# Performance work log

Hardware: AMD Instinct MI355X
Metric: run time of the kernel (lower is better)

## Reference

```python
import jax
import jax.numpy as jnp
from jax import lax
import numpy as np

D_MODEL = 1024
BATCH = 8
SEQ = 4096
DEPTH = 2

GRID_W = 64
CTX_LEN = 256
EPS = 1e-6

NA_HEADS = 8
NA_HEAD_DIM = 64
NA_WIN_R = 8
NA_WIN_C = 16
NA_WIDTH = NA_HEADS * NA_HEAD_DIM

CONV_CH = 256
CONV_WIDTH = 31

GLA_HEADS = 4
GLA_DK = 32
GLA_DV = 64
GLA_GATE_RANK = 16
GLA_TAU = 16.0
GLA_CHUNK = 64
GLA_K = GLA_HEADS * GLA_DK
GLA_V = GLA_HEADS * GLA_DV
ROPE_THETA = 10000.0

MIX_WIDTH = NA_WIDTH + CONV_CH + GLA_V
D_FF = 4 * D_MODEL
IN_SPLITS = (NA_WIDTH, NA_WIDTH, NA_WIDTH, 2 * CONV_CH, GLA_K, GLA_K, GLA_V, GLA_V, GLA_GATE_RANK, GLA_GATE_RANK)
IN_WIDTH = 3 * NA_WIDTH + 2 * CONV_CH + 2 * GLA_K + 2 * GLA_V + 2 * GLA_GATE_RANK


def rms_norm(x, g):
    xf = x.astype(jnp.float32)
    y = xf * lax.rsqrt(jnp.mean(xf * xf, axis=-1, keepdims=True) + EPS)
    return (y * g.astype(jnp.float32)).astype(x.dtype)


def layer_norm(x, g, b):
    xf = x.astype(jnp.float32)
    mu = jnp.mean(xf, axis=-1, keepdims=True)
    var = jnp.mean(jnp.square(xf - mu), axis=-1, keepdims=True)
    y = (xf - mu) * lax.rsqrt(var + EPS)
    return (y * g.astype(jnp.float32) + b.astype(jnp.float32)).astype(x.dtype)


def modulate(h, shift, scale):
    return h * (1.0 + scale) + shift


def split_heads(t, n_heads, head_dim):
    return t.reshape(t.shape[0], t.shape[1], n_heads, head_dim)


def split_columns(u):
    offsets = np.cumsum(IN_SPLITS)[:-1].tolist()
    return jnp.split(u, offsets, axis=-1)


def axial_rope(t):
    n, d = t.shape[1], t.shape[-1]
    half = d // 2
    n_freq = half // 2
    pos = jnp.arange(n)
    inv_freq = ROPE_THETA ** (-jnp.arange(n_freq, dtype=jnp.float32) / n_freq)
    tf = t.astype(jnp.float32)

    def rotate(u, p):
        ang = p.astype(jnp.float32)[:, None] * inv_freq[None, :]
        cos = jnp.cos(ang)[None, :, None, :]
        sin = jnp.sin(ang)[None, :, None, :]
        u1, u2 = u[..., :n_freq], u[..., n_freq:]
        return jnp.concatenate([u1 * cos - u2 * sin, u1 * sin + u2 * cos], axis=-1)

    out = jnp.concatenate([rotate(tf[..., :half], pos // GRID_W), rotate(tf[..., half:], pos % GRID_W)], axis=-1)
    return out.astype(t.dtype)


def neighborhood_attention(q, k, v, k_ctx, v_ctx, rpb, rows):
    b = q.shape[0]
    wr = min(NA_WIN_R, rows)
    n_loc = wr * NA_WIN_C
    qg = q.reshape(b, rows, GRID_W, NA_HEADS, NA_HEAD_DIM)
    kg = k.reshape(b, rows, GRID_W, NA_HEADS, NA_HEAD_DIM)
    vg = v.reshape(b, rows, GRID_W, NA_HEADS, NA_HEAD_DIM)
    cols = jnp.arange(GRID_W)
    col_start = jnp.clip(cols - NA_WIN_C // 2, 0, GRID_W - NA_WIN_C)
    col_idx = col_start[:, None] + jnp.arange(NA_WIN_C)[None, :]
    col_off = col_idx - cols[:, None] + (NA_WIN_C - 1)

    def row_block(r):
        r0 = jnp.clip(r - wr // 2, 0, rows - wr)
        q_r = lax.dynamic_index_in_dim(qg, r, axis=1, keepdims=False)
        k_win = lax.dynamic_slice_in_dim(kg, r0, wr, axis=1)[:, :, col_idx]
        v_win = lax.dynamic_slice_in_dim(vg, r0, wr, axis=1)[:, :, col_idx]
        row_off = r0 + jnp.arange(wr) - r + (NA_WIN_R - 1)
        bias = rpb[:, row_off[:, None, None], col_off[None, :, :]]
        bias = jnp.transpose(bias, (0, 2, 1, 3))[None].astype(jnp.float32)
        s_loc = jnp.einsum('bqhd,brqchd->bhqrc', q_r, k_win).astype(jnp.float32) + bias
        s_ctx = jnp.einsum('bqhd,blhd->bhql', q_r, k_ctx).astype(jnp.float32)
        s = jnp.concatenate([s_loc.reshape(b, NA_HEADS, GRID_W, n_loc), s_ctx], axis=-1)
        p = jax.nn.softmax(s, axis=-1).astype(v.dtype)
        p_loc = p[..., :n_loc].reshape(b, NA_HEADS, GRID_W, wr, NA_WIN_C)
        return (jnp.einsum('bhqrc,brqchd->bqhd', p_loc, v_win)
                + jnp.einsum('bhql,blhd->bqhd', p[..., n_loc:], v_ctx))

    o = lax.map(row_block, jnp.arange(rows))
    return jnp.transpose(o, (1, 0, 2, 3, 4)).reshape(b, rows * GRID_W, NA_WIDTH)


def context_attention(q, k, v):
    s = jnp.einsum('blhd,bmhd->bhlm', q, k).astype(jnp.float32)
    p = jax.nn.softmax(s, axis=-1).astype(v.dtype)
    o = jnp.einsum('bhlm,bmhd->blhd', p, v)
    return o.reshape(o.shape[0], o.shape[1], NA_WIDTH)


def conv_module(u, conv_w, conv_b, ln_g, ln_b, pw_w, pw_b):
    a, g = jnp.split(u, 2, axis=-1)
    h = a * jax.nn.sigmoid(g)
    h = lax.conv_general_dilated(
        h, conv_w[:, None, :].astype(h.dtype), window_strides=(1,),
        padding=[(CONV_WIDTH // 2, CONV_WIDTH // 2)],
        dimension_numbers=('NWC', 'WIO', 'NWC'), feature_group_count=CONV_CH) + conv_b
    h = jax.nn.silu(layer_norm(h, ln_g, ln_b))
    return h @ pw_w + pw_b


def gla_log_decay(z, w, b):
    a = (z @ w + b).astype(jnp.float32)
    return (jax.nn.log_sigmoid(a) / GLA_TAU).reshape(z.shape[0], z.shape[1], GLA_HEADS, GLA_DK)


def gla_chunked_scan(q, k, v, log_a, s0):
    b, n = q.shape[0], q.shape[1]
    n_chunks = n // GLA_CHUNK

    def to_chunks(t):
        t = t.astype(jnp.float32).reshape(b, n_chunks, GLA_CHUNK, t.shape[2], t.shape[3])
        return jnp.transpose(t, (1, 0, 3, 2, 4))

    mask = jnp.tril(jnp.ones((GLA_CHUNK, GLA_CHUNK), dtype=bool))[:, :, None]

    def step(state, inp):
        q_c, k_c, v_c, la_c = inp
        cum = jnp.cumsum(la_c, axis=2)
        rel = jnp.exp(jnp.where(mask, cum[:, :, :, None, :] - cum[:, :, None, :, :], -jnp.inf))
        att = jnp.einsum('bhtd,bhsd,bhtsd->bhts', q_c, k_c, rel)
        out = (jnp.einsum('bhts,bhsv->bhtv', att, v_c)
               + jnp.einsum('bhtd,bhdv->bhtv', q_c * jnp.exp(cum), state))
        last = cum[:, :, -1:, :]
        state = (jnp.exp(last[:, :, 0, :])[..., None] * state
                 + jnp.einsum('bhsd,bhsv->bhdv', k_c * jnp.exp(last - cum), v_c))
        return state, out

    state, out = lax.scan(step, s0, (to_chunks(q), to_chunks(k), to_chunks(v), to_chunks(log_a)))
    out = jnp.transpose(out, (1, 0, 3, 2, 4)).reshape(b, n, GLA_HEADS, GLA_DV)
    return out.astype(v.dtype), state


def gla_bidirectional(q, k, v, la_fwd, la_bwd, s_fwd0, s_bwd0):
    o_f, s_f = gla_chunked_scan(q, k, v, la_fwd, s_fwd0)
    o_b, s_b = gla_chunked_scan(q[:, ::-1], k[:, ::-1], v[:, ::-1], la_bwd[:, ::-1], s_bwd0)
    return o_f + o_b[:, ::-1], s_f, s_b


def gla_output(o, r, g):
    o = rms_norm(o, g)
    return o.reshape(o.shape[0], o.shape[1], GLA_V).astype(r.dtype) * jax.nn.silu(r)


def squared_relu_mlp(h, w1, w2):
    return jnp.square(jax.nn.relu(h @ w1)) @ w2


def hybrid_layer(x, xc, c, c_ctx, p, rows, need_ctx_out):
    b = x.shape[0]
    mod = jax.nn.silu(c) @ p['w_ada'] + p['b_ada']
    mod_c = jax.nn.silu(c_ctx) @ p['w_ada'] + p['b_ada']
    sh_a, sc_a, g_a, sh_m, sc_m, g_m = jnp.split(mod[:, None, :], 6, axis=-1)
    sh_ac, sc_ac, g_ac, sh_mc, sc_mc, g_mc = jnp.split(mod_c, 6, axis=-1)

    h = modulate(rms_norm(x, p['norm1_g']), sh_a, sc_a)
    hc = modulate(rms_norm(xc, p['norm1_g']), sh_ac, sc_ac)
    qa, ka, va, ub, qg, kg, vg, rg, zf, zb = split_columns(h @ p['w_in'])
    qac, kac, vac, ubc, qgc, kgc, vgc, rgc, zfc, zbc = split_columns(hc @ p['w_in'])

    na_scale = NA_HEAD_DIM ** -0.5
    k_ctx = rms_norm(split_heads(kac, NA_HEADS, NA_HEAD_DIM), p['na_k_g'])
    v_ctx = split_heads(vac, NA_HEADS, NA_HEAD_DIM)
    o_a = neighborhood_attention(
        rms_norm(split_heads(qa, NA_HEADS, NA_HEAD_DIM), p['na_q_g']) * na_scale,
        rms_norm(split_heads(ka, NA_HEADS, NA_HEAD_DIM), p['na_k_g']),
        split_heads(va, NA_HEADS, NA_HEAD_DIM), k_ctx, v_ctx, p['na_rpb'], rows)

    o_b = conv_module(ub, p['conv_w'], p['conv_b'], p['conv_ln_g'], p['conv_ln_b'], p['conv_pw_w'], p['conv_pw_b'])

    gla_scale = GLA_DK ** -0.5
    zero_state = jnp.zeros((b, GLA_HEADS, GLA_DK, GLA_DV), jnp.float32)
    o_gc, s_f, s_b = gla_bidirectional(
        split_heads(qgc, GLA_HEADS, GLA_DK) * gla_scale, split_heads(kgc, GLA_HEADS, GLA_DK),
        split_heads(vgc, GLA_HEADS, GLA_DV),
        gla_log_decay(zfc, p['gla_gw_f'], p['gla_gb_f']), gla_log_decay(zbc, p['gla_gw_b'], p['gla_gb_b']),
        zero_state, zero_state)
    o_g, _, _ = gla_bidirectional(
        axial_rope(split_heads(qg, GLA_HEADS, GLA_DK)) * gla_scale, axial_rope(split_heads(kg, GLA_HEADS, GLA_DK)),
        split_heads(vg, GLA_HEADS, GLA_DV),
        gla_log_decay(zf, p['gla_gw_f'], p['gla_gb_f']), gla_log_decay(zb, p['gla_gw_b'], p['gla_gb_b']),
        s_f, s_b)
    o_c = gla_output(o_g, rg, p['gla_out_g'])

    x = x + g_a * (jnp.concatenate([o_a, o_b, o_c], axis=-1) @ p['w_out'])
    x = x + g_m * squared_relu_mlp(modulate(rms_norm(x, p['norm2_g']), sh_m, sc_m), p['w_mlp_in'], p['w_mlp_out'])
    if not need_ctx_out:
        return x, None

    o_ac = context_attention(rms_norm(split_heads(qac, NA_HEADS, NA_HEAD_DIM), p['na_q_g']) * na_scale, k_ctx, v_ctx)
    o_bc = conv_module(ubc, p['conv_w'], p['conv_b'], p['conv_ln_g'], p['conv_ln_b'], p['conv_pw_w'], p['conv_pw_b'])
    o_cc = gla_output(o_gc, rgc, p['gla_out_g'])
    xc = xc + g_ac * (jnp.concatenate([o_ac, o_bc, o_cc], axis=-1) @ p['w_out'])
    xc = xc + g_mc * squared_relu_mlp(modulate(rms_norm(xc, p['norm2_g']), sh_mc, sc_mc), p['w_mlp_in'], p['w_mlp_out'])
    return x, xc


def setup_inputs(seed: int = 0) -> dict:
    key = jax.random.key(seed)
    ks = jax.random.split(key, 32)
    D = D_MODEL

    def nrm(k, shape, s):
        return jax.random.normal(k, shape, jnp.float32) * s

    return {
        'x': nrm(ks[0], (BATCH, SEQ, D), 1.0),
        'c': nrm(ks[1], (BATCH, D), 1.0),
        'ctx': nrm(ks[2], (BATCH, CTX_LEN, D), 1.0),
        'c_ctx': nrm(ks[3], (D,), 1.0),
        'w_ada': nrm(ks[4], (DEPTH, D, 6 * D), D ** -0.5),
        'b_ada': nrm(ks[5], (DEPTH, 6 * D), 0.02),
        'norm1_g': 1.0 + nrm(ks[6], (DEPTH, D), 0.02),
        'w_in': nrm(ks[7], (DEPTH, D, IN_WIDTH), D ** -0.5),
# ... rest of the reference not shown
```

## Files before the change

### kernel.hip

```cpp
#include <hip/hip_runtime.h>
#include <hip/hip_cooperative_groups.h>
#include <cstdio>
namespace cg = cooperative_groups;

#ifndef MK_ONE_LAUNCH
#define MK_ONE_LAUNCH 1
#endif

#define LAS __attribute__((address_space(3)))
typedef unsigned short bf16_t;
typedef short bf16x8 __attribute__((ext_vector_type(8)));
typedef float f32x4 __attribute__((ext_vector_type(4)));
typedef float f32x2 __attribute__((ext_vector_type(2)));
typedef unsigned u32x4 __attribute__((ext_vector_type(4)));
typedef unsigned u32x2 __attribute__((ext_vector_type(2)));

constexpr int DM = 1024, NBATCH = 8, SEQ = 4096, CTXL = 256, DEPTH = 2;
constexpr int NLAT = NBATCH * SEQ, NCTX = NBATCH * CTXL, MTOT = NLAT + NCTX;
constexpr int NIN = 3072, DFF = 4096, INW = 2848;
constexpr int C_QA = 0, C_KA = 512, C_VA = 1024, C_UA = 1536, C_UG = 1792, C_QG = 2048, C_KG = 2176, C_VG = 2304, C_RG = 2560, C_GF = 2816, C_GB = 2944;
constexpr float EPS = 1e-6f;
constexpr int NCHUNK = 68;
constexpr int NGU = NBATCH * NCHUNK * 4;

// ... 457 lines not shown
        }
    }
}

__device__ __forceinline__ void stage_ctx(Frame& F, const bf16_t* ctx0, int h, int l) {
    LAS bf16_t* VTC = (LAS bf16_t*)(F.lds + NA_VTC); LAS float* RKC = (LAS float*)(F.lds + NA_RKC);
    if (F.tid < 64) ((LAS float*)(F.lds + NA_GQ))[F.tid] = F.IN(8)[l * 64 + F.tid] * F.IN(9)[l * 64 + F.tid] * (0.125f * 1.4426950408889634f);
#pragma unroll
    for (int it = 0; it < 4; ++it) {
        const int item = it * 512 + F.tid, key = item >> 3, dg = item & 7;
        const bf16x8 v = *(const bf16x8*)(ctx0 + (size_t)key * NIN + C_VA + h * 64 + dg * 8);
        const bf16x8 kk = *(const bf16x8*)(ctx0 + (size_t)key * NIN + C_KA + h * 64 + dg * 8);
        const int kx = key ^ (dg << 3);
#pragma unroll
        for (int i = 0; i < 8; ++i) VTC[(dg * 8 + i) * VTC_STRIDE + kx] = (bf16_t)v[i];
        *(LAS bf16x8*)(F.lds + NA_KC + ((((key >> 4) * 2 + (dg >> 2)) * 64) + (dg & 3) * 16 + (key & 15)) * 16) = kk;
        float ss = sumsq8(kk); ss += SHX(ss, 1); ss += SHX(ss, 2); ss += SHX(ss, 4);
        if (dg == 0) RKC[key] = rsqrtf(ss * (1.0f / 64.0f) + EPS);
    }
}

__device__ __forceinline__ void na_store(Frame& F, int h, int qrow0, const f32x4 (&o)[4], float inv) {
    const int fr = F.lane & 15, fq = F.lane >> 4;
    bf16_t* op = F.MIX + (size_t)(qrow0 + fr) * DM + h * 64 + 4 * fq;
#pragma unroll
    for (int nb = 0; nb < 4; ++nb) { const f32x4 r = o[nb] * inv; u32x2 w; w.x = cvt_pk_bf16(r[0], r[1]); w.y = cvt_pk_bf16(r[2], r[3]); *(u32x2*)(op + nb * 16) = w; }
}

__device__ __forceinline__ void na_band(Frame& F, int l, int unit, bool stage_shared) {
    const int qb = F.wave & 3, half = F.wave >> 2;
    const int b = unit >> 6, h = (unit >> 3) & 7, R = (unit & 7) * 8;
    LAS bf16_t* VTL = (LAS bf16_t*)(F.lds + NA_VTL); LAS bf16_t* VTC = (LAS bf16_t*)(F.lds + NA_VTC); LAS float* RKL = (LAS float*)(F.lds + NA_RKL);
    const bf16_t* lat = F.U + (size_t)(b * SEQ) * NIN; const bf16_t* ctx0 = F.U + (size_t)(NLAT + b * CTXL) * NIN;
    const int skey = F.tid >> 3, sdg = F.tid & 7, skx = skey ^ (sdg << 3);
    const bf16_t* vsrc = lat + (size_t)skey * NIN + C_VA + h * 64 + sdg * 8;
    const bf16_t* ksrc = lat + (size_t)skey * NIN + C_KA + h * 64 + sdg * 8;
#define NA_R0(r_) ((r_) - 4 < 0 ? 0 : ((r_) - 4 > 56 ? 56 : (r_) - 4))
    int hi = NA_R0(R + 1) + 7;
    {
        for (int krow = NA_R0(R); krow <= hi; ++krow) { const bf16x8 v = *(const bf16x8*)(vsrc + (size_t)krow * 64 * NIN), kk = *(const bf16x8*)(ksrc + (size_t)krow * 64 * NIN);
            LAS bf16_t* dst = VTL + (sdg * 8) * VTL_STRIDE + (krow % NSLOT) * 64 + skx;
#pragma unroll
            for (int i = 0; i < 8; ++i) dst[i * VTL_STRIDE] = (bf16_t)v[i];
            float ss = sumsq8(kk); ss += SHX(ss, 1); ss += SHX(ss, 2); ss += SHX(ss, 4);
            if (sdg == 0) RKL[(krow % NSLOT) * 64 + skey] = rsqrtf(ss * (1.0f / 64.0f) + EPS); }
        if (stage_shared) stage_ctx(F, ctx0, h, l);
        LAS float* rpb = (LAS float*)(F.lds + NA_RPB); const float* src = F.IN(10) + ((size_t)l * 8 + h) * 465; if (stage_shared && F.tid < 480) { const int rr_ = F.tid >> 5, cc_ = F.tid & 31; rpb[F.tid] = cc_ < 31 ? src[rr_ * 31 + cc_] * 1.4426950408889634f : -1e30f; }
    }
    __syncthreads();
    int kc0 = 16 * qb - 8; kc0 = kc0 < 0 ? 0 : (kc0 > 32 ? 32 : kc0);
    for (int it2 = 0; it2 < 4; ++it2) {
        asm volatile("" : "+v"(F.lane)); const bf16_t* ctxp = ctx0; asm volatile("" : "+s"(ctxp));
        const int rA = R + 2 * it2, r = rA + half, r0 = NA_R0(r);
        int newhi = it2 < 3 ? NA_R0(rA + 3) + 7 : hi; newhi = newhi > 63 ? 63 : newhi;
        const int nnew = newhi - hi;
        bf16x8 pv0 = (bf16x8){0, 0, 0, 0, 0, 0, 0, 0}, pv1 = pv0, pk0 = pv0, pk1 = pv0;
        if (nnew > 0) { pv0 = *(const bf16x8*)(vsrc + (size_t)(hi + 1) * 64 * NIN); pk0 = *(const bf16x8*)(ksrc + (size_t)(hi + 1) * 64 * NIN); }
        if (nnew > 1) { pv1 = *(const bf16x8*)(vsrc + (size_t)(hi + 2) * 64 * NIN); pk1 = *(const bf16x8*)(ksrc + (size_t)(hi + 2) * 64 * NIN); }
        const int fr = F.lane & 15;
        const int qrow0 = b * SEQ + r * 64 + 16 * qb;
        bf16x8 qf[2];
        na_qfrag(F, h, F.U + (size_t)(qrow0 + fr) * NIN, qf);
        f32x4 oacc[4]; float mrun = -1e30f, lrun = 0.f;
#pragma unroll
        for (int nb = 0; nb < 4; ++nb) oacc[nb] = (f32x4){0.f, 0.f, 0.f, 0.f};
#pragma unroll 1
        for (int ph2 = 0; ph2 < 2; ++ph2) {
            asm volatile("" : "+v"(F.lane) :: "memory");
            f32x4 o[4]; float m1, l1;
            if (ph2 == 0) na_wave<false>(F, h, qf, ctxp, qb, 0, 0, VTC, VTC_STRIDE, 0, o, m1, l1);
            else {
                if (nnew > 0) { const int slot = (hi + 1) % NSLOT; LAS bf16_t* dst = VTL + (sdg * 8) * VTL_STRIDE + slot * 64 + skx;
#pragma unroll
                    for (int i = 0; i < 8; ++i) dst[i * VTL_STRIDE] = (bf16_t)pv0[i];
                    float ss = sumsq8(pk0); ss += SHX(ss, 1); ss += SHX(ss, 2); ss += SHX(ss, 4);
                    if (sdg == 0) RKL[slot * 64 + skey] = rsqrtf(ss * (1.0f / 64.0f) + EPS); }
                if (nnew > 1) { const int slot = (hi + 2) % NSLOT; LAS bf16_t* dst = VTL + (sdg * 8) * VTL_STRIDE + slot * 64 + skx;
#pragma unroll
                    for (int i = 0; i < 8; ++i) dst[i * VTL_STRIDE] = (bf16_t)pv1[i];
                    float ss = sumsq8(pk1); ss += SHX(ss, 1); ss += SHX(ss, 2); ss += SHX(ss, 4);
                    if (sdg == 0) RKL[slot * 64 + skey] = rsqrtf(ss * (1.0f / 64.0f) + EPS); }
                na_wave<true>(F, h, qf, lat + (size_t)(r0 * 64 + kc0) * NIN, qb, kc0, r0 - r + 7, VTL, VTL_STRIDE, r0, o, m1, l1);
            }
            const float M = fmaxf(mrun, m1), a1 = __builtin_amdgcn_exp2f(mrun - M), a2 = __builtin_amdgcn_exp2f(m1 - M);
#pragma unroll
            for (int nb = 0; nb < 4; ++nb) oacc[nb] = oacc[nb] * a1 + o[nb] * a2;
            lrun = lrun * a1 + l1 * a2; mrun = M;
        }
        na_store(F, h, qrow0, oacc, 1.0f / lrun);
        hi = newhi;
        __syncthreads();
    }
#undef NA_R0
}

__device__ __forceinline__ void na_ctx_unit(Frame& F, int l, int u2) {
    const int fr = F.lane & 15;
    const int b = u2 >> 4, qblk = (u2 >> 3) & 1, h = u2 & 7;
    LAS bf16_t* VTC = (LAS bf16_t*)(F.lds + NA_VTC);
    const bf16_t* ctx0 = F.U + (size_t)(NLAT + b * CTXL) * NIN;
    stage_ctx(F, ctx0, h, l);
    __syncthreads();
    const int qrow0 = NLAT + b * CTXL + qblk * 128 + 16 * F.wave;
    bf16x8 qf[2];
    na_qfrag(F, h, F.U + (size_t)(qrow0 + fr) * NIN, qf);
    f32x4 o[4]; float m1, l1;
    na_wave<false>(F, h, qf, ctx0, 0, 0, 0, VTC, VTC_STRIDE, 0, o, m1, l1);
    na_store(F, h, qrow0, o, 1.0f / l1);
    __syncthreads();
}

constexpr int CV_G = 0, CV_ACT = 65536, CV_END = 96256;
static_assert(CV_ACT + 64 * 264 * 2 <= LDS_BYTES, "conv lds");
__device__ __forceinline__ void conv_unit(Frame& F, int l, int unit) {
    const int fr = F.lane & 15, fq = F.lane >> 4;
    int row0, seq0, seqn;
    if (unit < 512) { row0 = unit * 64; seq0 = (unit >> 6) * SEQ; seqn = SEQ; } else { const int u2 = unit - 512; row0 = NLAT + u2 * 64; seq0 = NLAT + (u2 >> 2) * CTXL; seqn = CTXL; }
    LAS float* G = (LAS float*)(F.lds + CV_G);
    for (int item = F.tid; item < 94 * 32; item += 512) {
        const int i = item >> 5, c8 = (item & 31) * 8; const int row = row0 - 15 + i;
        f32x4 g0 = (f32x4){0.f, 0.f, 0.f, 0.f}, g1 = g0;
        if (row >= seq0 && row < seq0 + seqn) {
            const bf16x8 a = *(const bf16x8*)(F.U + (size_t)row * NIN + C_UA + c8), g = *(const bf16x8*)(F.U + (size_t)row * NIN + C_UG + c8);
#pragma unroll
            for (int e = 0; e < 4; ++e) { g0[e] = bf2f((bf16_t)a[e]) * sigmoidf_(bf2f((bf16_t)g[e])); g1[e] = bf2f((bf16_t)a[4 + e]) * sigmoidf_(bf2f((bf16_t)g[4 + e])); }
        }
        *(LAS f32x4*)(G + i * 256 + c8) = g0; *(LAS f32x4*)(G + i * 256 + c8 + 4) = g1;
    }
    __syncthreads();
    const int ch = F.tid & 255, tg = F.tid >> 8;
    float acc[32];
    {
        float w[31];
        const float* cw = F.IN(11) + (size_t)l * 31 * 256 + ch;
#pragma unroll
        for (int j = 0; j < 31; ++j) w[j] = cw[j * 256];
        const float cb = F.IN(12)[l * 256 + ch];
#pragma unroll
        for (int tb = 0; tb < 4; ++tb) {
            float xr[38];
#pragma unroll
            for (int i = 0; i < 38; ++i) xr[i] = G[(tg * 32 + tb * 8 + i) * 256 + ch];
#pragma unroll
            for (int o = 0; o < 8; ++o) { float a = cb;
#pragma unroll
                for (int j = 0; j < 31; ++j) a += w[j] * xr[o + j];
                acc[tb * 8 + o] = a; }
        }
    }
    __syncthreads();
#pragma unroll
    for (int t = 0; t < 32; ++t) G[(tg * 32 + t) * 256 + ch] = acc[t];
    __syncthreads();
    LAS bf16_t* ACT = (LAS bf16_t*)(F.lds + CV_ACT);
    {
        const f32x4 lg = *(const f32x4*)(F.IN(13) + l * 256 + F.lane * 4), lb = *(const f32x4*)(F.IN(14) + l * 256 + F.lane * 4);
#pragma unroll
        for (int tt = 0; tt < 8; ++tt) { const int t = F.wave * 8 + tt;
            const f32x4 v = *(const LAS f32x4*)(G + t * 256 + F.lane * 4);
            float s = v[0] + v[1] + v[2] + v[3];
#pragma unroll
            for (int o = 1; o < 64; o <<= 1) s += SHX(s, o);
            const float mu = s * (1.0f / 256.0f);
            const f32x4 dv = v - mu; float q = dv[0] * dv[0] + dv[1] * dv[1] + dv[2] * dv[2] + dv[3] * dv[3];
#pragma unroll
            for (int o = 1; o < 64; o <<= 1) q += SHX(q, o);
            const float rs = rsqrtf(q * (1.0f / 256.0f) + EPS);
            float y[4];
#pragma unroll
            for (int e = 0; e < 4; ++e) y[e] = siluf_(dv[e] * rs * lg[e] + lb[e]);
            u32x2 w; w.x = cvt_pk_bf16(y[0], y[1]); w.y = cvt_pk_bf16(y[2], y[3]);
            *(LAS u32x2*)(ACT + t * 264 + F.lane * 4) = w; }
    }
    __syncthreads();
    f32x4 o[4][2];
#pragma unroll
    for (int mb = 0; mb < 4; ++mb) { o[mb][0] = (f32x4){0.f, 0.f, 0.f, 0.f}; o[mb][1] = o[mb][0]; }
    const bf16_t* wp = F.Wpw + (size_t)l * 65536 + (size_t)(F.wave * 32 + fr) * 256 + 8 * fq;
#pragma unroll
    for (int ks = 0; ks < 8; ++ks) {
        const bf16x8 b0 = *(const bf16x8*)(wp + ks * 32), b1 = *(const bf16x8*)(wp + 16 * 256 + ks * 32);
#pragma unroll
        for (int mb = 0; mb < 4; ++mb) { const bf16x8 a = *(const LAS bf16x8*)(ACT + (mb * 16 + fr) * 264 + ks * 32 + 8 * fq);
            o[mb][0] = mfma16(b0, a, o[mb][0]); o[mb][1] = mfma16(b1, a, o[mb][1]); }
    }
#pragma unroll
    for (int nn = 0; nn < 2; ++nn) { const int n = F.wave * 32 + nn * 16 + 4 * fq; const f32x4 pb = *(const f32x4*)(F.IN(16) + l * 256 + n);
#pragma unroll
        for (int mb = 0; mb < 4; ++mb) { const f32x4 r = o[mb][nn] + pb; u32x2 w; w.x = cvt_pk_bf16(r[0], r[1]); w.y = cvt_pk_bf16(r[2], r[3]);
            *(u32x2*)(F.MIX + (size_t)(row0 + mb * 16 + fr) * DM + 512 + n) = w; } }
    __syncthreads();
}

struct GlaLd { bf16x8 af, ab, qo, qp, ko, kp, v0, v1; };
__device__ __forceinline__ void gla_unit_decode(int unit, int& b, int& cc, int& h, int& row0);
__device__ __forceinline__ void gla_load(Frame& F, int pair, GlaLd& g) {
    const int slot = F.wave >> 2, w4 = F.wave & 3, t4 = F.tid & 255;
    int b, cc, h, row0; gla_unit_decode(pair * 2 + slot, b, cc, h, row0);
    const bf16_t* rp = F.U + (size_t)(row0 + F.lane) * NIN;
    g.af = *(const bf16x8*)(rp + C_GF + h * 32 + 8 * w4); g.ab = *(const bf16x8*)(rp + C_GB + h * 32 + 8 * w4);
    g.qo = *(const bf16x8*)(rp + C_QG + h * 32 + 8 * w4); g.qp = *(const bf16x8*)(rp + C_QG + h * 32 + 8 * (w4 ^ 1));
    g.ko = *(const bf16x8*)(rp + C_KG + h * 32 + 8 * w4); g.kp = *(const bf16x8*)(rp + C_KG + h * 32 + 8 * (w4 ^ 1));
    g.v0 = *(const bf16x8*)(F.U + (size_t)(row0 + (t4 >> 3)) * NIN + C_VG + h * 64 + (t4 & 7) * 8);
    g.v1 = *(const bf16x8*)(F.U + (size_t)(row0 + 32 + (t4 >> 3)) * NIN + C_VG + h * 64 + (t4 & 7) * 8);
}
__device__ __forceinline__ void gla_prep(Frame& F, const GlaLd& g, int l, int b, int cc, int h, int row0, int w4, float (&qF)[8], float (&kF)[8], float (&qB)[8], float (&kB)[8], float (&totF)[8], float (&totB)[8]) {
    const int lane = F.lane;
    const bf16x8 af = g.af, ab = g.ab, qo = g.qo, qp = g.qp, ko = g.ko, kp = g.kp;
    const float* gbf = F.IN(18) + l * 128 + h * 32 + 8 * w4; const float* gbb = F.IN(20) + l * 128 + h * 32 + 8 * w4;
    const bool isctx = cc < 4;
    const int p = (w4 < 2) ? (cc - 4) : lane;
    const float qscale = 0.17677669529663687f;
#pragma unroll
    for (int i = 0; i < 8; ++i) {
        const float laf = logsigmoidf_(bf2f((bf16_t)af[i]) + gbf[i]) * (1.0f / 16.0f), lab = logsigmoidf_(bf2f((bf16_t)ab[i]) + gbb[i]) * (1.0f / 16.0f);
        const float cf = wave_scan_incl(laf), pb = wave_scan_incl(lab);
        totF[i] = __int_as_float(__builtin_amdgcn_readlane(__float_as_int(cf), 63)); totB[i] = __int_as_float(__builtin_amdgcn_readlane(__float_as_int(pb), 63));
        const float cb = totB[i] - pb + lab;
        float q = bf2f((bf16_t)qo[i]), k = bf2f((bf16_t)ko[i]);
        if (!isctx) {
            const float cs = F.rope[p * 8 + i], sn = F.rope[512 + p * 8 + i];
            const float q2 = bf2f((bf16_t)qp[i]), k2 = bf2f((bf16_t)kp[i]);
            if (w4 & 1) { q = q2 * sn + q * cs; k = k2 * sn + k * cs; } else { q = q * cs - q2 * sn; k = k * cs - k2 * sn; }
        }
        q *= qscale;
        const float ef = __expf(cf), eb = __expf(cb);
        qF[i] = q * ef; kF[i] = k * __expf(-cf); qB[i] = q * eb; kB[i] = k * __expf(-cb);
    }
}
__device__ __forceinline__ void gla_unit_decode(int unit, int& b, int& cc, int& h, int& row0) {
    h = unit & 3; const int t = unit >> 2; cc = t % NCHUNK; b = t / NCHUNK;
    row0 = cc < 4 ? NLAT + b * CTXL + cc * 64 : b * SEQ + (cc - 4) * 64;
}
__device__ __forceinline__ void gla_stage_vt(const GlaLd& g, LAS bf16_t* VT, int t4) {
    const int s = t4 >> 3, dg = t4 & 7;
#pragma unroll
    for (int i = 0; i < 8; ++i) { VT[(dg * 8 + i) * 72 + s] = (bf16_t)g.v0[i]; VT[(dg * 8 + i) * 72 + 32 + s] = (bf16_t)g.v1[i]; }
}

constexpr int GL_SLOT = 18432 + 256;
__device__ __forceinline__ void gla_local_pair(Frame& F, int l, int pair, const GlaLd& g) {
    const int fr = F.lane & 15, fq = F.lane >> 4;
    const int slot = F.wave >> 2, w4 = F.wave & 3, t4 = F.tid & 255;
    const int unit = pair * 2 + slot; int b, cc, h, row0; gla_unit_decode(unit, b, cc, h, row0);
    LAS unsigned char* sb = F.lds + slot * GL_SLOT;
    LAS bf16_t* KT[2] = {(LAS bf16_t*)sb, (LAS bf16_t*)(sb + 4608)}; LAS bf16_t* VT = (LAS bf16_t*)(sb + 9216); LAS float* TOT = (LAS float*)(sb + 18432);
    {
        float qF[8], kF[8], qB[8], kB[8], totF[8], totB[8];
        gla_prep(F, g, l, b, cc, h, row0, w4, qF, kF, qB, kB, totF, totB);
#pragma unroll
        for (int i = 0; i < 8; ++i) { KT[0][(8 * w4 + i) * 72 + F.lane] = f2bf(kF[i]); KT[1][(8 * w4 + i) * 72 + F.lane] = f2bf(kB[i]); }
        {
            bf16_t* gq = F.GQK + (size_t)unit * 8192 + F.lane * 32 + 8 * w4; u32x4 w;
            w.x = cvt_pk_bf16(qF[0], qF[1]); w.y = cvt_pk_bf16(qF[2], qF[3]); w.z = cvt_pk_bf16(qF[4], qF[5]); w.w = cvt_pk_bf16(qF[6], qF[7]); *(u32x4*)(gq) = w;
            w.x = cvt_pk_bf16(kF[0], kF[1]); w.y = cvt_pk_bf16(kF[2], kF[3]); w.z = cvt_pk_bf16(kF[4], kF[5]); w.w = cvt_pk_bf16(kF[6], kF[7]); *(u32x4*)(gq + 2048) = w;
            w.x = cvt_pk_bf16(qB[0], qB[1]); w.y = cvt_pk_bf16(qB[2], qB[3]); w.z = cvt_pk_bf16(qB[4], qB[5]); w.w = cvt_pk_bf16(qB[6], qB[7]); *(u32x4*)(gq + 4096) = w;
            w.x = cvt_pk_bf16(kB[0], kB[1]); w.y = cvt_pk_bf16(kB[2], kB[3]); w.z = cvt_pk_bf16(kB[4], kB[5]); w.w = cvt_pk_bf16(kB[6], kB[7]); *(u32x4*)(gq + 6144) = w;
        }
        if (F.lane == 0) {
#pragma unroll
            for (int i = 0; i < 8; ++i) { TOT[8 * w4 + i] = totF[i]; TOT[32 + 8 * w4 + i] = totB[i];
                F.dec[(size_t)(unit * 2 + 0) * 32 + 8 * w4 + i] = __expf(totF[i]); F.dec[(size_t)(unit * 2 + 1) * 32 + 8 * w4 + i] = __expf(totB[i]); } }
    }
    gla_stage_vt(g, VT, t4);
    __syncthreads();
    {
#pragma unroll
        for (int it2 = 0; it2 < 2; ++it2) { const int item = it2 * 256 + t4, dv = item >> 3, s8 = (item & 7) * 8;
            *(u32x4*)(F.GVT + (size_t)unit * 4096 + dv * 64 + s8) = *(const LAS u32x4*)(VT + dv * 72 + s8); }
    }
    const int dir = w4 >> 1, mb = w4 & 1;
    f32x4 acc[4];
#pragma unroll
    for (int nb = 0; nb < 4; ++nb) acc[nb] = (f32x4){0.f, 0.f, 0.f, 0.f};
#pragma unroll
    for (int ks = 0; ks < 2; ++ks) { const bf16x8 a = *(const LAS bf16x8*)(KT[dir] + (mb * 16 + fr) * 72 + ks * 32 + 8 * fq);
#pragma unroll
        for (int nb = 0; nb < 4; ++nb) { const bf16x8 vb = *(const LAS bf16x8*)(VT + (nb * 16 + fr) * 72 + ks * 32 + 8 * fq); acc[nb] = mfma16(a, vb, acc[nb]); } }
    f32x4 sc4;
#pragma unroll
    for (int j = 0; j < 4; ++j) sc4[j] = __expf(TOT[dir * 32 + mb * 16 + 4 * fq + j]);
#pragma unroll
    for (int nb = 0; nb < 4; ++nb) *(f32x4*)(F.dST + (size_t)(unit * 2 + dir) * 2048 + (nb * 16 + fr) * 32 + mb * 16 + 4 * fq) = acc[nb] * sc4;
    __syncthreads();
}

__device__ void phase_gla_scan(Frame& F) {
    for (int e = F.bid * 512 + F.tid; e < NBATCH * 4 * 2 * 2048; e += F.G * 512) {
        const int inner = e & 2047, dir = (e >> 11) & 1, h = (e >> 12) & 3, b = e >> 14, d = inner & 31;
        float S = 0.f;
#pragma unroll 4
        for (int step = 0; step < NCHUNK; ++step) {
            const int cc = dir == 0 ? step : (step < 4 ? 3 - step : 71 - step);
            const int unit = (b * NCHUNK + cc) * 4 + h; const size_t idx = (size_t)(unit * 2 + dir) * 2048 + inner;
            F.SinT[idx] = f2bf(S);
            S = F.dec[(size_t)(unit * 2 + dir) * 32 + d] * S + F.dST[idx];
        }
    }
}

__device__ __forceinline__ void gla_out_wave(Frame& F, int l, int unit, int tb) {
    const int fr = F.lane & 15, fq = F.lane >> 4;
    int b, cc, h, row0; gla_unit_decode(unit, b, cc, h, row0);
    const bf16_t* gq = F.GQK + (size_t)unit * 8192; const bf16_t* gv = F.GVT + (size_t)unit * 4096;
    bf16x8 qa2[2], kb2[2][4], sb2[2][4];
    union VFrag { bf16x8 v; u32x2 h2[2]; } vb2[2][4];
#pragma unroll
    for (int dir = 0; dir < 2; ++dir) {
        qa2[dir] = *(const bf16x8*)(gq + dir * 4096 + (tb * 16 + fr) * 32 + 8 * fq);
#pragma unroll
        for (int sbk = 0; sbk < 4; ++sbk) { const bool valid = dir == 0 ? (sbk <= tb) : (sbk >= tb);
            kb2[dir][sbk] = valid ? *(const bf16x8*)(gq + dir * 4096 + 2048 + (sbk * 16 + fr) * 32 + 8 * fq) : (bf16x8){0, 0, 0, 0, 0, 0, 0, 0}; }
#pragma unroll
        for (int nb = 0; nb < 4; ++nb) sb2[dir][nb] = *(const bf16x8*)(F.SinT + (size_t)(unit * 2 + dir) * 2048 + (nb * 16 + fr) * 32 + 8 * fq);
    }
#pragma unroll
    for (int ks = 0; ks < 2; ++ks)
#pragma unroll
        for (int nb = 0; nb < 4; ++nb) { vb2[ks][nb].h2[0] = *(const u32x2*)(gv + (nb * 16 + fr) * 64 + ks * 32 + 4 * fq); vb2[ks][nb].h2[1] = *(const u32x2*)(gv + (nb * 16 + fr) * 64 + ks * 32 + 16 + 4 * fq); }
    u32x2 rw4[4]; f32x4 og4[4];
    const size_t orow = (size_t)(row0 + tb * 16 + fr);
#pragma unroll
    for (int nb = 0; nb < 4; ++nb) { rw4[nb] = *(const u32x2*)(F.U + orow * NIN + C_RG + h * 64 + nb * 16 + 4 * fq); og4[nb] = *(const f32x4*)(F.IN(21) + l * 64 + nb * 16 + 4 * fq); }
    f32x4 o[4];
#pragma unroll
    for (int nb = 0; nb < 4; ++nb) o[nb] = (f32x4){0.f, 0.f, 0.f, 0.f};
#pragma unroll
    for (int dir = 0; dir < 2; ++dir) {
        const bf16x8 qa = qa2[dir];
        f32x4 at[4];
#pragma unroll
        for (int sbk = 0; sbk < 4; ++sbk) {
            const bool valid = dir == 0 ? (sbk <= tb) : (sbk >= tb);
            at[sbk] = (f32x4){0.f, 0.f, 0.f, 0.f};
            if (valid) at[sbk] = mfma16(kb2[dir][sbk], qa, at[sbk]);
            if (sbk == tb) {
#pragma unroll
                for (int j = 0; j < 4; ++j) { const bool keep = dir == 0 ? (4 * fq + j <= fr) : (4 * fq + j >= fr); at[sbk][j] = keep ? at[sbk][j] : 0.f; } }
        }
#pragma unroll
        for (int ks = 0; ks < 2; ++ks) {
            union { bf16x8 v; unsigned u[4]; } pb;
            pb.u[0] = cvt_pk_bf16(at[2 * ks][0], at[2 * ks][1]); pb.u[1] = cvt_pk_bf16(at[2 * ks][2], at[2 * ks][3]);
            pb.u[2] = cvt_pk_bf16(at[2 * ks + 1][0], at[2 * ks + 1][1]); pb.u[3] = cvt_pk_bf16(at[2 * ks + 1][2], at[2 * ks + 1][3]);
#pragma unroll
            for (int nb = 0; nb < 4; ++nb) o[nb] = mfma16(vb2[ks][nb].v, pb.v, o[nb]); }
#pragma unroll
        for (int nb = 0; nb < 4; ++nb) o[nb] = mfma16(sb2[dir][nb], qa, o[nb]);
    }
    {
        float ss = 0.f;
#pragma unroll
        for (int nb = 0; nb < 4; ++nb) ss += o[nb][0] * o[nb][0] + o[nb][1] * o[nb][1] + o[nb][2] * o[nb][2] + o[nb][3] * o[nb][3];
        ss += SHX(ss, 16); ss += SHX(ss, 32);
        const float rinv = rsqrtf(ss * (1.0f / 64.0f) + EPS);
        const size_t row = (size_t)(row0 + tb * 16 + fr);
#pragma unroll
        for (int nb = 0; nb < 4; ++nb) { const int dv = nb * 16 + 4 * fq;
            const u32x2 rw = rw4[nb]; const f32x4 og = og4[nb];
            const float r0_ = __uint_as_float(rw.x << 16), r1_ = __uint_as_float(rw.x & 0xffff0000u), r2_ = __uint_as_float(rw.y << 16), r3_ = __uint_as_float(rw.y & 0xffff0000u);
            u32x2 w; w.x = cvt_pk_bf16(o[nb][0] * rinv * og[0] * siluf_(r0_), o[nb][1] * rinv * og[1] * siluf_(r1_));
            w.y = cvt_pk_bf16(o[nb][2] * rinv * og[2] * siluf_(r2_), o[nb][3] * rinv * og[3] * siluf_(r3_));
            *(u32x2*)(F.MIX + row * DM + 768 + h * 64 + dv) = w; }
    }
}

__device__ void phase_mixers(Frame& F, int l) {
    const int n_na = 512 + (l == 0 ? 128 : 0), n_cv = 512 + (l == 0 ? 32 : 0), n_gl = NGU / 2;
    for (int it = F.bid; it < n_na + n_cv; it += F.G) {
        frame_refresh(F);
        if (it < n_na) {
            if (it < 512) {
                const int wb = it & 255, second = it >> 8, rest = wb >> 3;
                na_band(F, l, ((wb & 7) << 6) | ((rest >> 2) << 3) | ((rest & 3) * 2 + second), second == 0 || F.G != 256);
            } else na_ctx_unit(F, l, it - 512); }
        else conv_unit(F, l, it - n_na);
    }
    const int base = n_na + n_cv;
    int it = base + ((F.bid - base % F.G) + F.G) % F.G;
    frame_refresh(F);
    GlaLd cur;
    if (it < base + n_gl) gla_load(F, it - base, cur);
    for (; it < base + n_gl; it += F.G) {
        frame_refresh(F);
        GlaLd nxt = cur;
        if (it + F.G < base + n_gl) gla_load(F, it + F.G - base, nxt);
        gla_local_pair(F, l, it - base, cur);
        cur = nxt;
    }
}
__device__ void phase_gla_out(Frame& F, int l) {
    for (int it = F.bid * 8 + F.wave; it < NGU * 4; it += F.G * 8) gla_out_wave(F, l, it >> 2, it & 3);
}

#define XB_TMO      128
#define XB_XCNT(j)  (256  + 64 * (j))
#define XB_XSUB(j)  (1280 + 64 * (j))
#define XB_XGEN(j)  (2304 + 64 * (j))
#define XB_TOP      3328
#define XB_TOPGEN   3392
#define XCD_BAR_WORDS 3456
#define XB_SPIN_CAP (1u << 23)
__device__ __forceinline__ unsigned xb_ld(unsigned* p)              { return __hip_atomic_load(p, __ATOMIC_RELAXED, __HIP_MEMORY_SCOPE_AGENT); }
__device__ __forceinline__ unsigned xb_add(unsigned* p, unsigned v) { return __hip_atomic_fetch_add(p, v, __ATOMIC_RELAXED, __HIP_MEMORY_SCOPE_AGENT); }
__device__ __forceinline__ unsigned xb_xcc_id() { return (unsigned)__builtin_amdgcn_s_getreg((3 << 11) | 20) & 0xFu; }
#define XB_SPIN(cond, bar) do { unsigned _sp = 0; while (cond) { __builtin_amdgcn_s_sleep(1); \
    if ((++_sp & 255u) == 0u) { if (xb_ld(&(bar)[XB_TMO])) break; if (_sp > XB_SPIN_CAP) { atomicAdd(&(bar)[XB_TMO], 1u); break; } } } } while (0)
struct XcdBarrier { unsigned* bar; unsigned x; volatile LAS unsigned* st; };
__device__ __forceinline__ XcdBarrier xcd_barrier_post(unsigned* bar, volatile LAS unsigned* st) {
    XcdBarrier b; b.bar = bar; b.x = xb_xcc_id(); b.st = st;
    if (threadIdx.x == 0) (void)xb_add(&bar[XB_XCNT(b.x)], 1u);
    return b;
}
__device__ __forceinline__ void xcd_barrier_complete(unsigned* bar, unsigned x, unsigned& nloc, unsigned& nx) {
    const unsigned G = gridDim.x * gridDim.y * gridDim.z;
    unsigned sum, cnt, mine, sp = 0u;
    for (;;) {
        sum = 0u; cnt = 0u; mine = 0u;
#pragma unroll
        for (unsigned j = 0; j < 16; ++j) { const unsigned c = xb_ld(&bar[XB_XCNT(j)]); sum += c; cnt += (c > 0u) ? 1u : 0u; mine = (j == x) ? c : mine; }
        if (sum == G) break;
        __builtin_amdgcn_s_sleep(1);
        if ((++sp & 255u) == 0u) { if (xb_ld(&bar[XB_TMO])) break; if (sp > XB_SPIN_CAP) { atomicAdd(&bar[XB_TMO], 1u); break; } }
    }
    nloc = mine > 0u ? mine : 1u; nx = cnt > 0u ? cnt : 1u;
}
__device__ __forceinline__ void xcd_barrier(const XcdBarrier& b, const bool t0) {
    asm volatile("s_waitcnt vmcnt(0)" ::: "memory");
    __syncthreads();
    if (t0) {
        unsigned* bar = b.bar;
        __builtin_amdgcn_s_waitcnt(0);
        unsigned nloc = b.st[0], nx = b.st[1];
        if (nloc == 0u) { xcd_barrier_complete(bar, b.x, nloc, nx); b.st[0] = nloc; b.st[1] = nx; }
        const unsigned old = xb_add(&bar[XB_XSUB(b.x)], 1u);
        const unsigned gen = old / nloc;
        if (old + 1u == (gen + 1u) * nloc) {
            __builtin_amdgcn_fence(__ATOMIC_RELEASE, "agent");
            asm volatile("s_waitcnt vmcnt(0)" ::: "memory");
            const unsigned og = xb_add(&bar[XB_TOP], 1u);
            const unsigned tg = og / nx;
            if (og + 1u == (tg + 1u) * nx) xb_add(&bar[XB_TOPGEN], 1u);
            else XB_SPIN(xb_ld(&bar[XB_TOPGEN]) == tg, bar);
            __builtin_amdgcn_fence(__ATOMIC_ACQUIRE, "agent");
            xb_add(&bar[XB_XGEN(b.x)], 1u);
            asm volatile("s_waitcnt vmcnt(0)" ::: "memory");
        } else {
            XB_SPIN(xb_ld(&bar[XB_XGEN(b.x)]) == gen, bar);
            __builtin_amdgcn_fence(__ATOMIC_ACQUIRE, "agent");
            asm volatile("s_waitcnt vmcnt(0)" ::: "memory");
        }
    }
    __syncthreads();
}

constexpr int N_PHASES = 1 + 9 * DEPTH;

__device__ __forceinline__ void run_phase(Frame& F, int ph) {
#ifndef PH_MASK
#define PH_MASK 0x3ff
#endif
    if (ph == 0) { if (PH_MASK & 1) phase_setup(F); return; }
    const int l = (ph - 1) / 9, s = (ph - 1) % 9;
    const float* modl = F.mod + (size_t)l * 9 * 6144;
    const float* xlat = l == 0 ? F.IN(0) : F.out;
    const float* xctx = l == 0 ? F.IN(2) : F.XC;
    const int Mfull = l == 0 ? MTOT : NLAT;
    pg8::StaticOrder S;
    switch (s) {
    case 0: if (PH_MASK & 2) phase_prep(F, xlat, xctx, modl, 0, 1024, F.IN(6) + l * DM, MTOT, l == 0 ? 0 : 8); break;
    case 1: if (PH_MASK & 4) { pg8::Gemm g{F.H, F.WtIn + (size_t)l * NIN * DM, MTOT, NIN, DM}; S.init(MTOT, NIN, F.G, F.bid, DM); pg8::EpiBf16<0> E{F.U, NIN}; pg8::gemm_phase(F.lds, F.tid, g, S, E); } break;
    case 2: if (PH_MASK & 8) phase_mixers(F, l); break;
    case 3: if (PH_MASK & 16) phase_gla_scan(F); break;
    case 4: if (PH_MASK & 32) phase_gla_out(F, l); break;
    case 5: if (PH_MASK & 64) { pg8::Gemm g{F.MIX, F.WtOut + (size_t)l * DM * DM, Mfull, DM, DM}; S.init(NLAT, DM, F.G, F.bid, DM); if (l == 0) S.add_split(32, 4); pg8::EpiResid E{xlat, xctx, F.out, F.XC, modl, 2048, F.dST}; pg8::gemm_phase(F.lds, F.tid, g, S, E); } break;
    case 6: if (PH_MASK & 128) phase_prep(F, F.out, l == 0 ? xctx : F.XC, modl, 3072, 4096, F.IN(23) + l * DM, Mfull, l == 0 ? 4 : 0); break;
    case 7: if (PH_MASK & 256) { pg8::Gemm g{F.H, F.Wt1 + (size_t)l * DFF * DM, Mfull, DFF, DM}; S.init(Mfull, DFF, F.G, F.bid, DM); pg8::EpiBf16<1> E{F.HID, DFF}; pg8::gemm_phase(F.lds, F.tid, g, S, E); } break;
    case 8: if (PH_MASK & 512) { pg8::Gemm g{F.HID, F.Wt2 + (size_t)l * DM * DFF, Mfull, DM, DFF}; S.init(NLAT, DM, F.G, F.bid, DFF); if (l == 0) S.add_split(32, 8); pg8::EpiResid E{F.out, F.XC, F.out, F.XC, modl, 5120, F.dST}; pg8::gemm_phase(F.lds, F.tid, g, S, E); } break;
    }
}

__global__ void __launch_bounds__(512, 2) mk_fwd(Args args) {
    extern __shared__ __attribute__((aligned(16))) unsigned char lds_raw[];
    const int wave0 = __builtin_amdgcn_readfirstlane((int)threadIdx.x >> 6);
    volatile LAS unsigned* bst = (volatile LAS unsigned*)((LAS unsigned char*)lds_raw + LDS_BYTES - 16);
    if (threadIdx.x == 0) { bst[0] = 0u; bst[1] = 0u; }
    __syncthreads();
    XcdBarrier xbar; xbar.bar = (unsigned*)(args.ws + WS_BAR); xbar.x = 0; xbar.st = bst;
    if (args.ph_hi - args.ph_lo > 1) xbar = xcd_barrier_post((unsigned*)(args.ws + WS_BAR), bst);
    for (int step = args.ph_lo; step < args.ph_hi; ++step) {
        int ph = step;
#ifdef PROBE_KIND
        { const int P = PROBE_KIND == 9 ? 0 : 1 + PROBE_KIND, Q = PROBE_KIND == 9 ? 1000 : 10 + PROBE_KIND; ph = step - (step > P ? 1 : 0) - (step > Q + 1 ? 1 : 0); }
#endif
        if (step > args.ph_lo) { if (args.ph_hi < 0) cg::this_grid().sync();
            else { unsigned on2 = ~0u; asm volatile("" : "+s"(on2)); xcd_barrier(xbar, wave0 == 0 && __builtin_amdgcn_mbcnt_hi(on2, __builtin_amdgcn_mbcnt_lo(on2, 0u)) == 0u); } }
        Frame F;
        unsigned ones = ~0u; int w0 = wave0; asm volatile("" : "+s"(ones), "+s"(w0));
        int tid = w0 * 64 + (int)__builtin_amdgcn_mbcnt_hi(ones, __builtin_amdgcn_mbcnt_lo(ones, 0u)); asm volatile("" : "+v"(tid));
        int bid = blockIdx.x, G = gridDim.x; asm volatile("" : "+s"(bid), "+s"(G));
        unsigned char* ws = args.ws; float* out = args.out; asm volatile("" : "+s"(ws), "+s"(out));
        const __attribute__((address_space(4))) fptr_t* kp = (const __attribute__((address_space(4))) fptr_t*)__builtin_amdgcn_kernarg_segment_ptr(); asm volatile("" : "+s"(kp));
        { LAS unsigned char* lb = (LAS unsigned char*)lds_raw; asm volatile("" : "+s"(lb)); F.lds = lb; }
        F.tid = tid; F.lane = tid & 63; F.wave = __builtin_amdgcn_readfirstlane(tid >> 6); F.G = G; F.bid = bid;
        F.inp = kp; F.out = out; F.ws = ws;
        frame_derive(F);
        run_phase(F, ph);
    }
}

extern "C" void kernel_launch(void* const* d_in, const int* in_sizes, int n_in, void* d_out, int out_size, void* d_ws, size_t ws_size, hipStream_t stream) {
    static int grid = 0;
    if (grid == 0) {
        if (n_in != 26 || ws_size < WS_END) { fprintf(stderr, "kernel_launch: unexpected n_in %d or ws_size %zu (< %zu)\n", n_in, ws_size, (size_t)WS_END); grid = -1; return; }
        int dev = 0, cus = 0, per_cu = 0;
        hipGetDevice(&dev); hipDeviceGetAttribute(&cus, hipDeviceAttributeMultiprocessorCount, dev);
        if (hipFuncSetAttribute((const void*)mk_fwd, hipFuncAttributeMaxDynamicSharedMemorySize, LDS_BYTES) != hipSuccess) { fprintf(stderr, "kernel_launch: hipFuncSetAttribute failed\n"); grid = -1; return; }
        if (hipOccupancyMaxActiveBlocksPerMultiprocessor(&per_cu, (const void*)mk_fwd, 512, LDS_BYTES) != hipSuccess || per_cu < 1) { fprintf(stderr, "kernel_launch: occupancy query %d\n", per_cu); per_cu = 1; }
        (void)hipGetLastError();
        grid = cus;
    }
    if (grid < 0) return;
    Args a{};
    for (int i = 0; i < 26; ++i) a.in[i] = (const float*)d_in[i];
    a.out = (float*)d_out; a.ws = (unsigned char*)d_ws;
#if MK_ONE_LAUNCH
    if (hipMemsetAsync((char*)d_ws + WS_BAR, 0, 16384, stream) != hipSuccess) { fprintf(stderr, "kernel_launch: memset failed\n"); return; }
#ifdef PROBE_KIND
    a.ph_lo = 0; a.ph_hi = N_PHASES + (PROBE_KIND == 9 ? 1 : 2);
#else
    a.ph_lo = 0; a.ph_hi = N_PHASES;
#endif
    void* kargs[] = {&a};
    hipError_t e = hipLaunchCooperativeKernel((const void*)mk_fwd, dim3(grid), dim3(512), kargs, LDS_BYTES, stream);
    if (e != hipSuccess) fprintf(stderr, "cooperative launch failed: %s (grid %d)\n", hipGetErrorString(e), grid);
#else
#ifndef RUN_PHASES
#define RUN_PHASES N_PHASES
#endif
    for (int ph = 0; ph < RUN_PHASES; ++ph) {
        a.ph_lo = ph; a.ph_hi = ph + 1;
        hipLaunchKernelGGL(mk_fwd, dim3(grid), dim3(512), LDS_BYTES, stream, a);
    }
#endif
}
```

Baseline: 2.712 ms.

## Route GLA attention tile through LDS and skip context chunks in last layer

The GLA output kernel now computes QK^T with swapped MFMA operands and writes the masked scores to a per-wave LDS buffer as bf16. It then reloads them in the operand layout needed for the PV product, which replaces the in-register pack trick and allows full 8-element V fragment loads. In the last layer the gla_out phase iterates only over latent chunks, skipping the 4 context chunks per batch whose output is not needed in the final result. The LDS round trip adds shared-memory traffic and explicit waits in exchange for simpler loads.

```diff
diff --git a/kernel.hip b/kernel.hip
--- a/kernel.hip
+++ b/kernel.hip
@@ -783,9 +783,9 @@
 __device__ __forceinline__ void gla_out_wave(Frame& F, int l, int unit, int tb) {
     const int fr = F.lane & 15, fq = F.lane >> 4;
     int b, cc, h, row0; gla_unit_decode(unit, b, cc, h, row0);
+    LAS bf16_t* ATT = (LAS bf16_t*)(F.lds + F.wave * 2304);
     const bf16_t* gq = F.GQK + (size_t)unit * 8192; const bf16_t* gv = F.GVT + (size_t)unit * 4096;
-    bf16x8 qa2[2], kb2[2][4], sb2[2][4];
-    union VFrag { bf16x8 v; u32x2 h2[2]; } vb2[2][4];
+    bf16x8 qa2[2], kb2[2][4], vb2[2][4], sb2[2][4];
 #pragma unroll
     for (int dir = 0; dir < 2; ++dir) {
         qa2[dir] = *(const bf16x8*)(gq + dir * 4096 + (tb * 16 + fr) * 32 + 8 * fq);
@@ -798,7 +798,7 @@
 #pragma unroll
     for (int ks = 0; ks < 2; ++ks)
 #pragma unroll
-        for (int nb = 0; nb < 4; ++nb) { vb2[ks][nb].h2[0] = *(const u32x2*)(gv + (nb * 16 + fr) * 64 + ks * 32 + 4 * fq); vb2[ks][nb].h2[1] = *(const u32x2*)(gv + (nb * 16 + fr) * 64 + ks * 32 + 16 + 4 * fq); }
+        for (int nb = 0; nb < 4; ++nb) vb2[ks][nb] = *(const bf16x8*)(gv + (nb * 16 + fr) * 64 + ks * 32 + 8 * fq);
     u32x2 rw4[4]; f32x4 og4[4];
     const size_t orow = (size_t)(row0 + tb * 16 + fr);
 #pragma unroll
@@ -809,25 +809,24 @@
 #pragma unroll
     for (int dir = 0; dir < 2; ++dir) {
         const bf16x8 qa = qa2[dir];
-        f32x4 at[4];
 #pragma unroll
         for (int sbk = 0; sbk < 4; ++sbk) {
             const bool valid = dir == 0 ? (sbk <= tb) : (sbk >= tb);
-            at[sbk] = (f32x4){0.f, 0.f, 0.f, 0.f};
-            if (valid) at[sbk] = mfma16(kb2[dir][sbk], qa, at[sbk]);
-            if (sbk == tb) {
-#pragma unroll
-                for (int j = 0; j < 4; ++j) { const bool keep = dir == 0 ? (4 * fq + j <= fr) : (4 * fq + j >= fr); at[sbk][j] = keep ? at[sbk][j] : 0.f; } }
-        }
-#pragma unroll
-        for (int ks = 0; ks < 2; ++ks) {
-            union { bf16x8 v; unsigned u[4]; } pb;
-            pb.u[0] = cvt_pk_bf16(at[2 * ks][0], at[2 * ks][1]); pb.u[1] = cvt_pk_bf16(at[2 * ks][2], at[2 * ks][3]);
-            pb.u[2] = cvt_pk_bf16(at[2 * ks + 1][0], at[2 * ks + 1][1]); pb.u[3] = cvt_pk_bf16(at[2 * ks + 1][2], at[2 * ks + 1][3]);
-#pragma unroll
-            for (int nb = 0; nb < 4; ++nb) o[nb] = mfma16(vb2[ks][nb].v, pb.v, o[nb]); }
+            f32x4 a = (f32x4){0.f, 0.f, 0.f, 0.f};
+            if (valid) a = mfma16(qa, kb2[dir][sbk], a);
+#pragma unroll
+            for (int j = 0; j < 4; ++j) { float v = a[j];
+                if (sbk == tb) { const bool keep = dir == 0 ? (fr <= 4 * fq + j) : (fr >= 4 * fq + j); v = keep ? v : 0.f; }
+                ATT[(4 * fq + j) * 72 + sbk * 16 + fr] = f2bf(v); }
+        }
+        asm volatile("s_waitcnt lgkmcnt(0)" ::: "memory");
+#pragma unroll
+        for (int ks = 0; ks < 2; ++ks) { const bf16x8 pa = *(const LAS bf16x8*)(ATT + fr * 72 + ks * 32 + 8 * fq);
+#pragma unroll
+            for (int nb = 0; nb < 4; ++nb) o[nb] = mfma16(vb2[ks][nb], pa, o[nb]); }
 #pragma unroll
         for (int nb = 0; nb < 4; ++nb) o[nb] = mfma16(sb2[dir][nb], qa, o[nb]);
+        asm volatile("s_waitcnt lgkmcnt(0)" ::: "memory");
     }
     {
         float ss = 0.f;
@@ -871,7 +870,12 @@
     }
 }
 __device__ void phase_gla_out(Frame& F, int l) {
-    for (int it = F.bid * 8 + F.wave; it < NGU * 4; it += F.G * 8) gla_out_wave(F, l, it >> 2, it & 3);
+    const bool last = l == DEPTH - 1; const int nit = last ? NBATCH * 64 * 4 * 4 : NGU * 4;
+    for (int it = F.bid * 8 + F.wave; it < nit; it += F.G * 8) {
+        const int u = it >> 2, rem = u & 255;
+        const int unit = last ? (((u >> 8) * NCHUNK + 4 + (rem >> 2)) * 4 + (rem & 3)) : u;
+        gla_out_wave(F, l, unit, it & 3);
+    }
 }
 
 #define XB_TMO      128
```

Result: no change. 2.700 ms (-0.4%).
